# Performance work log

Measured on AMD Instinct MI355X. Metric: run time of the kernel, lower is better.

Reference implementation:

```python
"""One layer of a hybrid bidirectional encoder trunk applied to two request groups that share the same weights.

Layer (post-norm, DeepNorm residual scaling alpha = (2*DEPTH)^(1/4)):
  x <- LN1(alpha*x + 0.5*SwiGLU_1(x))                 (macaron half-step FFN)
  x <- LN2(alpha*x + Mixer(x))                         (parallel gated token mixers)
  x <- LN3(alpha*x + 0.5*SwiGLU_2(x))                 (macaron half-step FFN)
Mixer: one combined input projection whose columns are partitioned into
  windowed GQA (16 q heads, 4 kv heads, head_dim 64, +/-128 window, per-head sink logit, partial rotary)
  bidirectional HGRN2 (8 heads, state 128x128, forward/backward forget gates and lower bounds)
  two per-channel sigmoid merge gates;
each branch is projected to D_MODEL, merged by the gates, then one output projection.
Inputs: x_prompt (BATCH, SEQ, D_MODEL), x_sample (DEC_BATCH, DEC_SEQ, D_MODEL).
Outputs: (y_prompt (BATCH, SEQ, D_MODEL), y_sample (DEC_BATCH, DEC_SEQ, D_MODEL)).
"""
import jax, jax.numpy as jnp
from jax import lax
import numpy as np

D_MODEL = 1024
BATCH = 16
SEQ = 4096
DEPTH = 1
DEC_BATCH = 1
DEC_SEQ = 16384

ATT_HEADS = 16
ATT_KV_HEADS = 4
ATT_HEAD_DIM = 64
ATT_GROUP = ATT_HEADS // ATT_KV_HEADS
WINDOW = 128
ATT_BLOCK = 128
ROT_DIM = ATT_HEAD_DIM // 4
ROPE_THETA = 500000.0
NEG_BIG = -1e30
HG_HEADS = 8
HG_DK = 128
HG_DV = 128
HG_CHUNK = 64
D_FF = 2816
LN_EPS = 1e-5
RMS_EPS = 1e-6
DN_ALPHA = (2.0 * DEPTH) ** 0.25
DN_BETA = (8.0 * DEPTH) ** -0.25
COL_WIDTHS = (ATT_HEADS * ATT_HEAD_DIM, ATT_KV_HEADS * ATT_HEAD_DIM, ATT_KV_HEADS * ATT_HEAD_DIM,
              HG_HEADS * HG_DK, HG_HEADS * HG_DK, HG_HEADS * HG_DK,
              HG_HEADS * HG_DV, HG_HEADS * HG_DV, D_MODEL, D_MODEL)
SPLIT_POINTS = tuple(int(s) for s in np.cumsum(COL_WIDTHS)[:-1])
D_IN_PROJ = int(sum(COL_WIDTHS))


def _layer_norm(x, g, b):
    xf = x.astype(jnp.float32)
    mu = jnp.mean(xf, axis=-1, keepdims=True)
    var = jnp.mean(jnp.square(xf - mu), axis=-1, keepdims=True)
    return ((xf - mu) * lax.rsqrt(var + LN_EPS)).astype(x.dtype) * g + b


def _swiglu(x, w_in, w_out):
    gate, up = jnp.split(x @ w_in, 2, axis=-1)
    return (jax.nn.silu(gate) * up) @ w_out


def _rope_partial(x, pos):
    half = ROT_DIM // 2
    inv = ROPE_THETA ** (-jnp.arange(half, dtype=jnp.float32) / half)
    ang = pos.astype(jnp.float32)[:, None] * inv[None, :]
    cos = jnp.cos(ang)[None, :, None, :].astype(x.dtype)
    sin = jnp.sin(ang)[None, :, None, :].astype(x.dtype)
    x1 = x[..., :half]
    x2 = x[..., half:ROT_DIM]
    return jnp.concatenate([x1 * cos - x2 * sin, x2 * cos + x1 * sin, x[..., ROT_DIM:]], axis=-1)


def _window_attention(q, k, v, sink):
    B, L = q.shape[0], q.shape[1]
    nb = L // ATT_BLOCK
    qb = q.reshape(B, nb, ATT_BLOCK, ATT_KV_HEADS, ATT_GROUP, ATT_HEAD_DIM)
    pad = ((0, 0), (ATT_BLOCK, ATT_BLOCK), (0, 0), (0, 0))
    kb = jnp.pad(k, pad).reshape(B, nb + 2, ATT_BLOCK, ATT_KV_HEADS, ATT_HEAD_DIM)
    vb = jnp.pad(v, pad).reshape(B, nb + 2, ATT_BLOCK, ATT_KV_HEADS, ATT_HEAD_DIM)
    kw = jnp.concatenate([kb[:, :-2], kb[:, 1:-1], kb[:, 2:]], axis=2)
    vw = jnp.concatenate([vb[:, :-2], vb[:, 1:-1], vb[:, 2:]], axis=2)
    qi = jnp.arange(ATT_BLOCK)[:, None]
    kj = jnp.arange(3 * ATT_BLOCK)[None, :] - ATT_BLOCK
    band = jnp.abs(kj - qi) <= WINDOW
    sink_l = sink.astype(jnp.float32).reshape(ATT_KV_HEADS, ATT_GROUP)[None, :, :, None, None]
    scale = ATT_HEAD_DIM ** -0.5

    def one_block(args):
        qn, kn, vn, n = args
        kpos = n * ATT_BLOCK + kj
        valid = band & (kpos >= 0) & (kpos < L)
        s = jnp.einsum('bqkgd,bskd->bkgqs', qn, kn).astype(jnp.float32) * scale
        s = jnp.where(valid, s, NEG_BIG)
        m = jnp.maximum(jnp.max(s, axis=-1, keepdims=True), sink_l)
        e = jnp.exp(s - m)
        p = e / (jnp.sum(e, axis=-1, keepdims=True) + jnp.exp(sink_l - m))
        return jnp.einsum('bkgqs,bskd->bqkgd', p.astype(vn.dtype), vn)

    out = lax.map(one_block, (jnp.swapaxes(qb, 0, 1), jnp.swapaxes(kw, 0, 1),
                              jnp.swapaxes(vw, 0, 1), jnp.arange(nb)))
    return jnp.swapaxes(out, 0, 1).reshape(B, L, ATT_HEADS * ATT_HEAD_DIM)


def _hgrn2_chunk_scan(q, k, v, logf):
    B, H, L, dk = q.shape
    dv = v.shape[-1]
    nc = L // HG_CHUNK
    q = q.reshape(B, H, nc, HG_CHUNK, dk)
    k = k.reshape(B, H, nc, HG_CHUNK, dk)
    v = v.reshape(B, H, nc, HG_CHUNK, dv)
    b = jnp.cumsum(logf.reshape(B, H, nc, HG_CHUNK, dk), axis=3)
    b_last = b[:, :, :, -1:, :]
    q_dec = q * jnp.exp(b)
    k_inv = k * jnp.exp(-b)
    k_end = k * jnp.exp(b_last - b)
    incl = jnp.tril(jnp.ones((HG_CHUNK, HG_CHUNK), dtype=bool))
    a = jnp.where(incl, jnp.einsum('bhnid,bhnjd->bhnij', q_dec, k_inv), 0.0)
    o_intra = jnp.einsum('bhnij,bhnje->bhnie', a, v)
    s_chunk = jnp.einsum('bhncd,bhnce->bhnde', k_end, v)
    decay = jnp.exp(b_last[:, :, :, 0, :])

    def step(s, inp):
        dec, sc = inp
        return dec[..., None] * s + sc, s

    s0 = jnp.zeros((B, H, dk, dv), jnp.float32)
    _, s_prev = lax.scan(step, s0, (jnp.moveaxis(decay, 2, 0), jnp.moveaxis(s_chunk, 2, 0)))
    s_prev = jnp.moveaxis(s_prev, 0, 2)
    o_inter = jnp.einsum('bhncd,bhnde->bhnce', q_dec, s_prev)
    return (o_intra + o_inter).reshape(B, H, L, dv)


def _hgrn2_branch(hq, hf_fwd, hf_bwd, hi, hg, lb_fwd, lb_bwd, norm_g):
    B, L = hq.shape[0], hq.shape[1]

    def heads(t):
        return t.astype(jnp.float32).reshape(B, L, HG_HEADS, -1).transpose(0, 2, 1, 3)

    q = heads(jax.nn.silu(hq))
    v = heads(hi)

    def direction(fz, lb, reverse):
        f = heads(lb + (1.0 - lb) * jax.nn.sigmoid(fz.astype(jnp.float32)))
        qq, kk, vv, lf = q, 1.0 - f, v, jnp.log(f)
        if reverse:
            qq, kk, vv, lf = (jnp.flip(t, axis=2) for t in (qq, kk, vv, lf))
        o = _hgrn2_chunk_scan(qq, kk, vv, lf)
        return jnp.flip(o, axis=2) if reverse else o

    o = direction(hf_fwd, lb_fwd, False) + direction(hf_bwd, lb_bwd, True)
    o = o * lax.rsqrt(jnp.mean(o * o, axis=-1, keepdims=True) + RMS_EPS) * norm_g.astype(jnp.float32)
    o = o.transpose(0, 2, 1, 3).reshape(B, L, HG_HEADS * HG_DV)
    return (o * jax.nn.silu(hg.astype(jnp.float32))).astype(hq.dtype)


def _mixer(x, w_in, sink, lb_fwd, lb_bwd, norm_g, w_o_attn, w_o_hgrn, w_out):
    B, L, _ = x.shape
    aq, ak, av, hq, hff, hfb, hi, hg, ga, gh = jnp.split(x @ w_in, SPLIT_POINTS, axis=-1)
    pos = jnp.arange(L)
    aq = _rope_partial(aq.reshape(B, L, ATT_HEADS, ATT_HEAD_DIM), pos)
    ak = _rope_partial(ak.reshape(B, L, ATT_KV_HEADS, ATT_HEAD_DIM), pos)
    av = av.reshape(B, L, ATT_KV_HEADS, ATT_HEAD_DIM)
    attn = _window_attention(aq, ak, av, sink) @ w_o_attn
    hgrn = _hgrn2_branch(hq, hff, hfb, hi, hg, lb_fwd, lb_bwd, norm_g) @ w_o_hgrn
    merged = jax.nn.sigmoid(ga) * attn + jax.nn.sigmoid(gh) * hgrn
    return merged @ w_out


def setup_inputs(seed: int = 0) -> dict:
    key = jax.random.key(seed)
    ks = jax.random.split(key, 20)
    f32 = jnp.float32
    nrm = lambda k, shape, s: jax.random.normal(k, shape, f32) * s
    return {
        "x_prompt": nrm(ks[0], (BATCH, SEQ, D_MODEL), 1.0),
        "x_sample": nrm(ks[1], (DEC_BATCH, DEC_SEQ, D_MODEL), 1.0),
        "ffn1_w_in": nrm(ks[2], (DEPTH, D_MODEL, 2 * D_FF), D_MODEL ** -0.5),
        "ffn1_w_out": nrm(ks[3], (DEPTH, D_FF, D_MODEL), DN_BETA * D_FF ** -0.5),
        "ln1_g": 1.0 + nrm(ks[4], (DEPTH, D_MODEL), 0.05),
        "ln1_b": nrm(ks[5], (DEPTH, D_MODEL), 0.02),
        "w_in": nrm(ks[6], (DEPTH, D_MODEL, D_IN_PROJ), D_MODEL ** -0.5),
        "attn_sink": nrm(ks[7], (DEPTH, ATT_HEADS), 0.5),
        "hgrn_lb": 1.0 + nrm(ks[8], (2, DEPTH + 1, HG_HEADS * HG_DK), 0.1),
        "hgrn_norm_g": 1.0 + nrm(ks[9], (DEPTH, HG_DV), 0.05),
        "w_o_attn": nrm(ks[10], (DEPTH, ATT_HEADS * ATT_HEAD_DIM, D_MODEL), (ATT_HEADS * ATT_HEAD_DIM) ** -0.5),
        "w_o_hgrn": nrm(ks[11], (DEPTH, HG_HEADS * HG_DV, D_MODEL), (HG_HEADS * HG_DV) ** -0.5),
        "w_out": nrm(ks[12], (DEPTH, D_MODEL, D_MODEL), DN_BETA * D_MODEL ** -0.5),
        "ln2_g": 1.0 + nrm(ks[13], (DEPTH, D_MODEL), 0.05),
        "ln2_b": nrm(ks[14], (DEPTH, D_MODEL), 0.02),
        "ffn2_w_in": nrm(ks[15], (DEPTH, D_MODEL, 2 * D_FF), D_MODEL ** -0.5),
        "ffn2_w_out": nrm(ks[16], (DEPTH, D_FF, D_MODEL), DN_BETA * D_FF ** -0.5),
        "ln3_g": 1.0 + nrm(ks[17], (DEPTH, D_MODEL), 0.05),
        "ln3_b": nrm(ks[18], (DEPTH, D_MODEL), 0.02),
    }


def reference(x_prompt, x_sample, ffn1_w_in, ffn1_w_out, ln1_g, ln1_b, w_in, attn_sink, hgrn_lb,
              hgrn_norm_g, w_o_attn, w_o_hgrn, w_out, ln2_g, ln2_b, ffn2_w_in, ffn2_w_out, ln3_g, ln3_b):
    lb_sched = jnp.cumsum(jax.nn.softmax(hgrn_lb.astype(jnp.float32), axis=1), axis=1)

    def trunk(x):
        for l in range(DEPTH):
            lb_f = lb_sched[0, l].astype(x.dtype)
            lb_b = lb_sched[1, l].astype(x.dtype)
            x = _layer_norm(DN_ALPHA * x + 0.5 * _swiglu(x, ffn1_w_in[l], ffn1_w_out[l]), ln1_g[l], ln1_b[l])
            mix = _mixer(x, w_in[l], attn_sink[l], lb_f, lb_b, hgrn_norm_g[l], w_o_attn[l], w_o_hgrn[l], w_out[l])
            x = _layer_norm(DN_ALPHA * x + mix, ln2_g[l], ln2_b[l])
            x = _layer_norm(DN_ALPHA * x + 0.5 * _swiglu(x, ffn2_w_in[l], ffn2_w_out[l]), ln3_g[l], ln3_b[l])
        return x

    y_prompt = trunk(x_prompt)
    y_sample = trunk(x_sample)
    return (y_prompt, y_sample)
```

## Files before the change

### kernel.hip

```cpp
#include <hip/hip_runtime.h>
#include <hip/hip_cooperative_groups.h>
#include <cstdio>
#include <cstdint>
namespace cg = cooperative_groups;
namespace pg8 {
#define PG8_LAS __attribute__((address_space(3)))
typedef unsigned short bf16_t;
typedef short bf16x8 __attribute__((ext_vector_type(8)));
typedef float f32x4 __attribute__((ext_vector_type(4)));
typedef unsigned u32x4 __attribute__((ext_vector_type(4)));
constexpr int BM = 256, BK = 64, HALF = 128, HTB = HALF * BK * 2  , STAGE_BYTES = 8 * HTB, NXCD = 8, WGM = 8;

__host__ __device__ __forceinline__ int lds_byte(int r, int c) { const int st = (r >> 4) * 2 + (c >> 5), rr = r & 15, cc = c & 31, ob = rr * 64 + cc * 2; return st * 1024 + (ob ^ (((ob >> 9) & 1) << 5)); }
__host__ __device__ __forceinline__ void stage_rc(int b, int& R, int& C) { const int st = b / 1024, sb = b % 1024, swz = sb ^ (((sb >> 9) & 1) << 5); R = (st >> 1) * 16 + swz / 64; C = (st & 1) * 32 + (swz % 64) / 2; }
__host__ __device__ __forceinline__ int perm32(int rho) { const int n = rho >> 4, i = rho & 15; return 8 * (i >> 2) + 4 * n + (i & 3); }

struct Unit { int pm, pn; };
struct Gemm { const bf16_t* A; const bf16_t* Bt; int M, N, K; };

struct StaticOrder {
    int nM, nN, nwg, G, c;
    __host__ __device__ void init(int M, int N, int G_, int c_) { nM = M / BM; nN = N / BM; nwg = nM * nN; G = G_; c = c_; }
    __host__ __device__ bool next(int i, Unit& u) const {
        const long L = (long)i * G + c; if (L >= nwg) return false;
// ... 97 lines not shown
        const bool has_next = S.next(ui + 1, nxt);
        const char* nA = has_next ? (const char*)g.A + (size_t)nxt.pm * tstep : cA; const char* nB = has_next ? (const char*)g.Bt + (size_t)nxt.pn * tstep : cB;
        for (int t = 0; t < nt; t += 2) {
            const bool last = (t == nt - 2);
            const char* a1 = cA + (size_t)(t + 1) * kstep;
            const char* a2 = last ? nA : cA + (size_t)(t + 2) * kstep; const char* b2 = last ? nB : cB + (size_t)(t + 2) * kstep;
            const char* a3 = a2 + kstep; const char* b3 = b2 + kstep;
            if (last && has_next) S.a_ready(nxt);
            if constexpr (SP2) {
            PG8_LDB(B0, 0, 0); PG8_LDB(B1, 0, 1); PG8_SCHED; PG8_LDA(At, 0, 0); PG8_STAGE(PG8_SA(1, 1), a1 + hstep, voffA);
            PG8_WAIT_V(8); PG8_WAIT_L(0); PG8_BAR; PG8_MMA(0, 0, At, B0); PG8_MMA(0, 1, At, B1); PG8_BAR; PG8_SCHED;
            PG8_LDA(At, 0, 1); PG8_STAGE(PG8_SB(0, 0), b2, voffB); PG8_STAGE(PG8_SB(0, 1), b2 + hstep, voffB); PG8_STAGE(PG8_SA(0, 0), a2, voffA);
            PG8_WAIT_V(8); PG8_WAIT_L(0); PG8_BAR; PG8_MMA(1, 0, At, B0); PG8_MMA(1, 1, At, B1); PG8_BAR; PG8_SCHED;
            PG8_LDB(B0, 1, 0); PG8_LDB(B1, 1, 1); PG8_SCHED; PG8_LDA(At, 1, 0); PG8_STAGE(PG8_SA(0, 1), a2 + hstep, voffA);
            PG8_WAIT_V(8); PG8_WAIT_L(0); PG8_BAR; PG8_MMA(0, 0, At, B0); PG8_MMA(0, 1, At, B1); PG8_BAR; PG8_SCHED;
            PG8_LDA(At, 1, 1); PG8_STAGE(PG8_SB(1, 0), b3, voffB); PG8_STAGE(PG8_SB(1, 1), b3 + hstep, voffB); PG8_STAGE(PG8_SA(1, 0), a3, voffA);
            PG8_WAIT_V(8); PG8_WAIT_L(0); PG8_BAR; PG8_MMA(1, 0, At, B0); PG8_MMA(1, 1, At, B1); PG8_BAR; PG8_SCHED;
            } else {
            PG8_LDB(B0, 0, 0); PG8_SCHED; PG8_LDA(At, 0, 0); PG8_STAGE(PG8_SA(1, 1), a1 + hstep, voffA);
            PG8_WAIT_L(8); PG8_BAR; PG8_WAIT_L(0); PG8_MMA(0, 0, At, B0); PG8_BAR; PG8_SCHED;
            PG8_LDB(B1, 0, 1); PG8_STAGE(PG8_SB(0, 0), b2, voffB);
            PG8_BAR; PG8_WAIT_L(0); PG8_MMA(0, 1, At, B1); PG8_BAR;
            PG8_LDA(At, 0, 1); PG8_STAGE(PG8_SA(0, 0), a2, voffA);
            PG8_BAR; PG8_WAIT_L(0); PG8_MMA(1, 0, At, B0); PG8_BAR; PG8_SCHED;
            PG8_STAGE(PG8_SB(0, 1), b2 + hstep, voffB);
            PG8_WAIT_V(6); PG8_BAR; PG8_MMA(1, 1, At, B1); PG8_BAR;
            PG8_LDB(B0, 1, 0); PG8_SCHED; PG8_LDA(At, 1, 0); PG8_STAGE(PG8_SA(0, 1), a2 + hstep, voffA);
            PG8_WAIT_L(8); PG8_BAR; PG8_WAIT_L(0); PG8_MMA(0, 0, At, B0); PG8_BAR; PG8_SCHED;
            PG8_LDB(B1, 1, 1); PG8_STAGE(PG8_SB(1, 0), b3, voffB);
            PG8_BAR; PG8_WAIT_L(0); PG8_MMA(0, 1, At, B1); PG8_BAR;
            PG8_LDA(At, 1, 1); PG8_STAGE(PG8_SA(1, 0), a3, voffA);
            PG8_BAR; PG8_WAIT_L(0); PG8_MMA(1, 0, At, B0); PG8_BAR; PG8_SCHED;
            PG8_STAGE(PG8_SB(1, 1), b3 + hstep, voffB);
            PG8_WAIT_V(6); PG8_BAR; PG8_MMA(1, 1, At, B1); PG8_BAR;
            }
        }
        if constexpr (ALIGN_EPI) { if (wr == 0) PG8_BAR; }
        if constexpr (!Epi::AFTER_DRAIN) { E(acc, cur, wr, wc, fr, fq); S.done(cur); }
        if (!has_next) break;
#pragma unroll
        for (int a = 0; a < 2; ++a)
#pragma unroll
            for (int b = 0; b < 2; ++b)
#pragma unroll
                for (int m = 0; m < 4; ++m)
#pragma unroll
                    for (int n = 0; n < 2; ++n) acc[a][b][m][n] = (f32x4){0.f, 0.f, 0.f, 0.f};
        cur = nxt; cA = nA; cB = nB; ++ui;
        if constexpr (ALIGN_EPI) { if (wr == 1) PG8_BAR; }
    }
    PG8_WAIT_V(0);
    if constexpr (!ALIGN_EPI) { if (wr == 0) PG8_BAR; }
    PG8_BAR;
    if constexpr (Epi::AFTER_DRAIN) { E.fused(acc, cur, wr, wc, fr, fq, lds, wid, lane); S.done(cur); }
#undef PG8_SA
#undef PG8_SB
#undef PG8_STAGE
#undef PG8_LDA
#undef PG8_LDB
#undef PG8_MMA
#undef PG8_WAIT_V
#undef PG8_WAIT_L
#undef PG8_BAR
#undef PG8_SCHED
}
}

#define LAS __attribute__((address_space(3)))
typedef unsigned short bf16_t;
typedef float f32x4 __attribute__((ext_vector_type(4)));
typedef short bf16x8 __attribute__((ext_vector_type(8)));
typedef unsigned u32x4 __attribute__((ext_vector_type(4)));
typedef unsigned u32x2 __attribute__((ext_vector_type(2)));

constexpr int NWAVES = 8, NTHR = 512;
constexpr int DM = 1024, DFF = 2816, DPROJ = 8704;
constexpr int M_PROMPT = 65536, M_ALL = 81920, GROWS = 16384, NGROUPS = 5;
constexpr int C_AQ = 0, C_AK = 1024, C_AV = 1280, C_HQ = 1536, C_HFF = 2560, C_HFB = 3584, C_HI = 4608, C_HG = 5632, C_GA = 6656, C_GH = 7680;
constexpr float LN_EPS = 1e-5f, RMS_EPS = 1e-6f;
constexpr float DN_ALPHA = 1.189207115002721f;

constexpr size_t MiB = 1u << 20;
constexpr size_t WS_W1IN = 0, WS_W1OUT = 11 * MiB, WS_WIN = 17 * MiB, WS_WOA = 34 * MiB, WS_WOH = 36 * MiB, WS_WOUT = 38 * MiB, WS_W2IN = 40 * MiB, WS_W2OUT = 51 * MiB;
constexpr size_t WS_XB = 64 * MiB;
constexpr size_t WS_H = 224 * MiB;
constexpr size_t WS_PROJ = 224 * MiB;
constexpr size_t WS_ATTO = 496 * MiB;
constexpr size_t WS_HGG = 528 * MiB;
constexpr size_t WS_SLOC = 560 * MiB;
constexpr size_t WS_DLOG = 592 * MiB;
constexpr size_t WS_OF = 594 * MiB;
constexpr size_t WS_OB = 658 * MiB;
constexpr size_t WS_T1 = 722 * MiB;
constexpr size_t WS_MRG = 786 * MiB;
constexpr size_t WS_END = 818 * MiB;
constexpr int LDS_BYTES = 147456;

struct Params { const float* in[19]; float* out; unsigned char* ws; };

__device__ __forceinline__ unsigned f2bf(float f) { unsigned u = __builtin_bit_cast(unsigned, f); return (u + 0x7fffu + ((u >> 16) & 1u)) >> 16; }
__device__ __forceinline__ unsigned pk2(float lo, float hi) { return f2bf(lo) | (f2bf(hi) << 16); }
__device__ __forceinline__ float bf2f(unsigned h) { return __builtin_bit_cast(float, h << 16); }
__device__ __forceinline__ float bflo(unsigned w) { return __builtin_bit_cast(float, w << 16); }
__device__ __forceinline__ float bfhi(unsigned w) { return __builtin_bit_cast(float, w & 0xffff0000u); }
__device__ __forceinline__ float sigmoidf_(float x) { return __builtin_amdgcn_rcpf(1.0f + __expf(-x)); }
__device__ __forceinline__ float siluf_(float x) { return x * sigmoidf_(x); }
__device__ __forceinline__ float wave_sum(float v) {
#pragma unroll
    for (int o = 1; o < 64; o <<= 1) v += __shfl_xor(v, o);
    return v;
}

namespace pg8 {
struct EpiSwiGLU {
    static constexpr bool PERM = true, AFTER_DRAIN = false;
    bf16_t* H; int ldh;
    __device__ __forceinline__ void operator()(const f32x4 (&acc)[2][2][4][2], const Unit& u, int wr, int wc, int fr, int fq) const {
        const int row0 = u.pm * BM + wr * 64 + fr, col0 = u.pn * 128 + wc * 32 + 8 * fq;
#pragma unroll
        for (int ai = 0; ai < 2; ++ai)
#pragma unroll
            for (int m = 0; m < 4; ++m) {
                bf16_t* rowp = H + (size_t)(row0 + ai * HALF + m * 16) * ldh + col0;
                float v[8];
#pragma unroll
                for (int n = 0; n < 2; ++n)
#pragma unroll
                    for (int e = 0; e < 4; ++e) { const float g = acc[ai][0][m][n][e], up = acc[ai][1][m][n][e]; v[n * 4 + e] = g * __builtin_amdgcn_rcpf(1.0f + __expf(-g)) * up; }
                u32x4 w; w.x = cvt_pk_bf16(v[0], v[1]); w.y = cvt_pk_bf16(v[2], v[3]); w.z = cvt_pk_bf16(v[4], v[5]); w.w = cvt_pk_bf16(v[6], v[7]);
                *(u32x4*)rowp = w;
            }
    }
};
struct EpiResid {
    static constexpr bool PERM = false, AFTER_DRAIN = false;
    const float* base0; const float* base1; int split; float* out; float alpha, scale;
    __device__ __forceinline__ void operator()(const f32x4 (&acc)[2][2][4][2], const Unit& u, int wr, int wc, int fr, int fq) const {
        const int row0 = u.pm * BM + wr * 64 + fr, col0 = u.pn * BM + wc * 32 + 4 * fq;
#pragma unroll
        for (int ai = 0; ai < 2; ++ai)
#pragma unroll
            for (int m = 0; m < 4; ++m) {
                const int r = row0 + ai * HALF + m * 16;
                const float* b = (r < split) ? base0 + (size_t)r * 1024 : base1 + (size_t)(r - split) * 1024;
                float* o = out + (size_t)r * 1024;
#pragma unroll
                for (int bj = 0; bj < 2; ++bj)
#pragma unroll
                    for (int n = 0; n < 2; ++n) { const int c = col0 + bj * HALF + n * 16; const f32x4 bs = *(const f32x4*)(b + c);
                        *(f32x4*)(o + c) = bs * alpha + acc[ai][bj][m][n] * scale; }
            }
    }
};
template <bool SECOND> struct EpiGate {
    static constexpr bool PERM = true, AFTER_DRAIN = false;
    const bf16_t* gate; int ldg; float* t1; bf16_t* mrg;
    __device__ __forceinline__ void operator()(const f32x4 (&acc)[2][2][4][2], const Unit& u, int wr, int wc, int fr, int fq) const {
        const int row0 = u.pm * BM + wr * 64 + fr, col0 = u.pn * BM + wc * 32 + 8 * fq;
#pragma unroll
        for (int ai = 0; ai < 2; ++ai)
#pragma unroll
            for (int m = 0; m < 4; ++m) {
                const int r = row0 + ai * HALF + m * 16;
#pragma unroll
                for (int bj = 0; bj < 2; ++bj) {
                    const int c = col0 + bj * HALF;
                    const u32x4 gw = *(const u32x4*)(gate + (size_t)r * ldg + c);
                    float g[8] = {bflo(gw.x), bfhi(gw.x), bflo(gw.y), bfhi(gw.y), bflo(gw.z), bfhi(gw.z), bflo(gw.w), bfhi(gw.w)};
                    float v[8];
#pragma unroll
                    for (int n = 0; n < 2; ++n)
#pragma unroll
                        for (int e = 0; e < 4; ++e) v[n * 4 + e] = __builtin_amdgcn_rcpf(1.0f + __expf(-g[n * 4 + e])) * acc[ai][bj][m][n][e];
                    float* tp = t1 + (size_t)r * 1024 + c;
                    if (!SECOND) { *(f32x4*)tp = (f32x4){v[0], v[1], v[2], v[3]}; *(f32x4*)(tp + 4) = (f32x4){v[4], v[5], v[6], v[7]}; }
                    else { const f32x4 a = *(const f32x4*)tp, b = *(const f32x4*)(tp + 4);
                        u32x4 w; w.x = cvt_pk_bf16(v[0] + a[0], v[1] + a[1]); w.y = cvt_pk_bf16(v[2] + a[2], v[3] + a[3]); w.z = cvt_pk_bf16(v[4] + b[0], v[5] + b[1]); w.w = cvt_pk_bf16(v[6] + b[2], v[7] + b[3]);
                        *(u32x4*)(mrg + (size_t)r * 1024 + c) = w; }
                }
            }
    }
};
}

__device__ __forceinline__ void p0_transpose_item(const float* W, int K, int N, bf16_t* WT, bool swiglu, LAS float* scr, int item, int lane) {
    const int nblk = N / 32, kb = item / nblk, nb = item % nblk, k0 = 64 * kb, n0 = 32 * nb;
    int r0 = n0;
    if (swiglu) { const int isup = n0 >= DFF ? 1 : 0, j = n0 - isup * DFF; r0 = 256 * (j >> 7) + 128 * isup + (j & 127); }
#pragma unroll 8
    for (int i = 0; i < 32; ++i) { const int kk = 2 * i + (lane >> 5); scr[kk * 33 + (lane & 31)] = W[(size_t)(k0 + kk) * N + n0 + (lane & 31)]; }
    asm volatile("s_waitcnt lgkmcnt(0)" ::: "memory");
    const int c = lane & 7;
#pragma unroll
// ... 263 lines not shown
                float* dst = (dir ? ob : of) + (size_t)tok * DM + head * 128 + 4 * fq;
#pragma unroll
                for (int d4 = 0; d4 < 4; ++d4) {
                    const int dt = 4 * dh + d4;
                    f32x4 o = (f32x4){0.f, 0.f, 0.f, 0.f};
#pragma unroll
                    for (int jc = 0; jc < 2; ++jc) {
                        const u32x2 v0 = *(const LAS u32x2*)(VT + (16 * dt + fr) * TS + (32 * jc + 4 * fq) * 2), v1 = *(const LAS u32x2*)(VT + (16 * dt + fr) * TS + (32 * jc + 16 + 4 * fq) * 2);
                        u32x4 vw; vw.x = v0.x; vw.y = v0.y; vw.z = v1.x; vw.w = v1.y;
                        o = __builtin_amdgcn_mfma_f32_16x16x32_bf16(__builtin_bit_cast(bf16x8, vw), pa[jc], o, 0, 0, 0);
                    }
#pragma unroll
                    for (int cc = 0; cc < 4; ++cc) { const bf16x8 sf = *(const LAS bf16x8*)(ST + (16 * dt + fr) * SS + (32 * cc + 8 * fq) * 2); o = __builtin_amdgcn_mfma_f32_16x16x32_bf16(sf, qf[cc], o, 0, 0, 0); }
                    *(f32x4*)(dst + 16 * dt) = o;
                }
                __syncthreads();
            }
            bf16x8 vf[2];
#pragma unroll
            for (int tc = 0; tc < 2; ++tc) vf[tc] = *(const LAS bf16x8*)(VT + (16 * wid + fr) * TS + (32 * tc + 8 * fq) * 2);
#pragma unroll
            for (int kt = 0; kt < 8; ++kt) {
                const f32x4 bl4 = *(const LAS f32x4*)(BL + 16 * kt + 4 * fq);
                f32x4 a = S[kt];
                a[0] *= __expf(bl4[0]); a[1] *= __expf(bl4[1]); a[2] *= __expf(bl4[2]); a[3] *= __expf(bl4[3]);
#pragma unroll
                for (int tc = 0; tc < 2; ++tc) { const bf16x8 kef = *(const LAS bf16x8*)(KE + (16 * kt + fr) * TS + (32 * tc + 8 * fq) * 2); a = __builtin_amdgcn_mfma_f32_16x16x32_bf16(kef, vf[tc], a, 0, 0, 0); }
                S[kt] = a;
                if (OUT) { u32x2 w; w.x = pk2(a[0], a[1]); w.y = pk2(a[2], a[3]); *(LAS u32x2*)(ST + (16 * wid + fr) * SS + (16 * kt + 4 * fq) * 2) = w; }
            }
        }
        if (!OUT) {
            float* sp = sloc + (size_t)item * 16384 + (16 * wid + fr) * 128 + 4 * fq;
#pragma unroll
            for (int kt = 0; kt < 8; ++kt) *(f32x4*)(sp + 16 * kt) = S[kt];
            if (tq == 0) dlog[item * 128 + ch] = dsum;
        }
    }
}

__device__ __forceinline__ void hgrn_chain_phase(float* sloc, const float* dlog, int L, int gtid, int NT) {
    const int nseg = L / 512, nseq = GROWS / L, nchain = nseq * 16;
    const int total = nchain * 4096;
    for (int idx = gtid; idx < total; idx += NT) {
        const int chain = idx >> 12, e4 = idx & 4095;
        const int sq = chain >> 4, hd = chain & 15, dir = hd & 1;
        const int dk = (e4 * 4) & 127;
        f32x4 run = (f32x4){0.f, 0.f, 0.f, 0.f};
        for (int s = 0; s < nseg; ++s) {
            const int seg = sq * nseg + (dir ? nseg - 1 - s : s);
            const int item = seg * 16 + hd;
            f32x4* sp = (f32x4*)(sloc + (size_t)item * 16384) + e4;
            const f32x4 tmp = *sp;
            const f32x4 dl = *(const f32x4*)(dlog + item * 128 + dk);
            *sp = run;
            run[0] = __expf(dl[0]) * run[0] + tmp[0]; run[1] = __expf(dl[1]) * run[1] + tmp[1]; run[2] = __expf(dl[2]) * run[2] + tmp[2]; run[3] = __expf(dl[3]) * run[3] + tmp[3];
        }
    }
}

__device__ __forceinline__ void hgrn_combine_phase(const float* of, const float* ob, const bf16_t* proj, const float* normg, bf16_t* hgg, int gw, int NGW, int lane) {
    float ng[16];
#pragma unroll
    for (int e = 0; e < 16; ++e) ng[e] = normg[(lane & 7) * 16 + e];
    for (int t = gw; t < GROWS; t += NGW) {
        const f32x4* a = (const f32x4*)(of + (size_t)t * DM + lane * 16);
        const f32x4* b = (const f32x4*)(ob + (size_t)t * DM + lane * 16);
        float o[16]; float ss = 0.f;
#pragma unroll
        for (int j = 0; j < 4; ++j) { const f32x4 x = a[j] + b[j]; o[4 * j] = x[0]; o[4 * j + 1] = x[1]; o[4 * j + 2] = x[2]; o[4 * j + 3] = x[3]; ss += (x[0] * x[0] + x[1] * x[1]) + (x[2] * x[2] + x[3] * x[3]); }
        ss += __shfl_xor(ss, 1); ss += __shfl_xor(ss, 2); ss += __shfl_xor(ss, 4);
        const float r = 1.0f / sqrtf(ss * (1.0f / 128.0f) + RMS_EPS);
        const u32x4* gp = (const u32x4*)(proj + (size_t)t * DPROJ + C_HG + lane * 16);
        const u32x4 g0 = gp[0], g1 = gp[1];
        const unsigned gwd[8] = {g0.x, g0.y, g0.z, g0.w, g1.x, g1.y, g1.z, g1.w};
        unsigned w[8];
#pragma unroll
        for (int j = 0; j < 8; ++j) { const float v0 = o[2 * j] * r * ng[2 * j] * siluf_(bflo(gwd[j])), v1 = o[2 * j + 1] * r * ng[2 * j + 1] * siluf_(bfhi(gwd[j])); w[j] = pk2(v0, v1); }
        u32x4* dp = (u32x4*)(hgg + (size_t)t * DM + lane * 16);
        dp[0] = (u32x4){w[0], w[1], w[2], w[3]}; dp[1] = (u32x4){w[4], w[5], w[6], w[7]};
    }
}

__global__ void __launch_bounds__(NTHR, 2) fwd_megakernel(Params p_unused) {
    typedef const volatile Params __attribute__((address_space(4))) * KParamsPtr;
    KParamsPtr pp = (KParamsPtr)__builtin_amdgcn_kernarg_segment_ptr();
#define PIN(i) ((const float*)pp->in[i])
#define WSP(off) ((unsigned char*)pp->ws + (off))
    extern __shared__ __attribute__((aligned(16))) unsigned char lds_raw[];
    cg::grid_group grid = cg::this_grid();
    LAS unsigned char* lds = (LAS unsigned char*)lds_raw;
    const int G = gridDim.x, NGW = G * NWAVES;
#define PHASE_VARS int tid = threadIdx.x, bid = blockIdx.x; asm volatile("" : "+v"(tid)); asm volatile("" : "+s"(bid)); const int lane = tid & 63, wid = __builtin_amdgcn_readfirstlane(tid >> 6), gw = bid * NWAVES + wid; (void)lane; (void)gw;
#define xb ((bf16_t*)WSP(WS_XB))
#define hb ((bf16_t*)WSP(WS_H))
#define xres ((float*)pp->out)

    { PHASE_VARS Params p; for (int i = 0; i < 19; ++i) p.in[i] = PIN(i); p.out = (float*)pp->out; p.ws = WSP(0); prologue_phase(p, lds, gw, NGW, wid, lane); }
    grid.sync();

    {
        PHASE_VARS pg8::Gemm g{xb, (const bf16_t*)(WSP(0) + WS_W1IN), M_ALL, 2 * DFF, DM}; pg8::StaticOrder S; S.init(M_ALL, 2 * DFF, G, bid);
        pg8::EpiSwiGLU E{hb, DFF};
        pg8::gemm_phase<pg8::EpiSwiGLU, pg8::StaticOrder, true, true>(lds, g, S, E, tid);
    }
    grid.sync();
    {
        PHASE_VARS pg8::Gemm g{hb, (const bf16_t*)(WSP(0) + WS_W1OUT), M_ALL, DM, DFF}; pg8::StaticOrder S; S.init(M_ALL, DM, G, bid);
        pg8::EpiResid E{PIN(0), PIN(1), M_PROMPT, xres, DN_ALPHA, 0.5f};
        pg8::gemm_phase<pg8::EpiResid, pg8::StaticOrder, true, true>(lds, g, S, E, tid);
    }
    grid.sync();
    { PHASE_VARS ln_phase(xres, xres, xb, PIN(4), PIN(5), gw, NGW, lane); }
    grid.sync();

#define proj ((bf16_t*)WSP(WS_PROJ))
#define atto ((bf16_t*)WSP(WS_ATTO))
#define hgg ((bf16_t*)WSP(WS_HGG))
#define sloc ((float*)WSP(WS_SLOC))
#define dlog ((float*)WSP(WS_DLOG))
#define of ((float*)WSP(WS_OF))
#define ob ((float*)WSP(WS_OB))
#define t1 ((float*)WSP(WS_T1))
#define mrg ((bf16_t*)WSP(WS_MRG))
    for (int grp = 0; grp < NGROUPS; ++grp) {
        const int L = (grp < 4) ? 4096 : 16384;
        const size_t r0 = (size_t)grp * GROWS;
        {
            PHASE_VARS pg8::Gemm g{xb + r0 * DM, (const bf16_t*)(WSP(0) + WS_WIN), GROWS, DPROJ, DM}; pg8::StaticOrder S; S.init(GROWS, DPROJ, G, bid);
            pg8::EpiBf16<0> E{proj, DPROJ, nullptr, 0, 0, 1.f};
            pg8::gemm_phase<pg8::EpiBf16<0>, pg8::StaticOrder, true, true>(lds, g, S, E, tid);
        }
        grid.sync();
        { PHASE_VARS attn_phase(lds, proj, atto, PIN(7), L, bid, G, tid); }
        { PHASE_VARS hgrn_phase<false>(lds, proj, PIN(8), sloc, dlog, of, ob, bid, G, tid); }
        grid.sync();
        { PHASE_VARS hgrn_chain_phase(sloc, dlog, L, bid * NTHR + tid, G * NTHR); }
        grid.sync();
        { PHASE_VARS hgrn_phase<true>(lds, proj, PIN(8), sloc, dlog, of, ob, bid, G, tid); }
        grid.sync();
        { PHASE_VARS hgrn_combine_phase(of, ob, proj, PIN(9), hgg, gw, NGW, lane); }
        grid.sync();
        {
            PHASE_VARS pg8::Gemm g{atto, (const bf16_t*)(WSP(0) + WS_WOA), GROWS, DM, DM}; pg8::StaticOrder S; S.init(GROWS, DM, G, bid);
            pg8::EpiGate<false> E{proj + C_GA, DPROJ, t1, mrg};
            pg8::gemm_phase<pg8::EpiGate<false>, pg8::StaticOrder, true, true>(lds, g, S, E, tid);
        }
        grid.sync();
        {
            PHASE_VARS pg8::Gemm g{hgg, (const bf16_t*)(WSP(0) + WS_WOH), GROWS, DM, DM}; pg8::StaticOrder S; S.init(GROWS, DM, G, bid);
            pg8::EpiGate<true> E{proj + C_GH, DPROJ, t1, mrg};
            pg8::gemm_phase<pg8::EpiGate<true>, pg8::StaticOrder, true, true>(lds, g, S, E, tid);
        }
        grid.sync();
        {
            PHASE_VARS pg8::Gemm g{mrg, (const bf16_t*)(WSP(0) + WS_WOUT), GROWS, DM, DM}; pg8::StaticOrder S; S.init(GROWS, DM, G, bid);
            pg8::EpiResid E{xres + r0 * DM, xres + r0 * DM, 1 << 30, xres + r0 * DM, DN_ALPHA, 1.0f};
            pg8::gemm_phase<pg8::EpiResid, pg8::StaticOrder, true, true>(lds, g, S, E, tid);
        }
        grid.sync();
    }
    { PHASE_VARS ln_phase(xres, xres, xb, PIN(13), PIN(14), gw, NGW, lane); }
    grid.sync();

    {
        PHASE_VARS pg8::Gemm g{xb, (const bf16_t*)(WSP(0) + WS_W2IN), M_ALL, 2 * DFF, DM}; pg8::StaticOrder S; S.init(M_ALL, 2 * DFF, G, bid);
        pg8::EpiSwiGLU E{hb, DFF};
        pg8::gemm_phase<pg8::EpiSwiGLU, pg8::StaticOrder, true, true>(lds, g, S, E, tid);
    }
    grid.sync();
    {
        PHASE_VARS pg8::Gemm g{hb, (const bf16_t*)(WSP(0) + WS_W2OUT), M_ALL, DM, DFF}; pg8::StaticOrder S; S.init(M_ALL, DM, G, bid);
        pg8::EpiResid E{xres, xres, 1 << 30, xres, DN_ALPHA, 0.5f};
        pg8::gemm_phase<pg8::EpiResid, pg8::StaticOrder, true, true>(lds, g, S, E, tid);
    }
    grid.sync();
    { PHASE_VARS ln_phase(xres, xres, nullptr, PIN(17), PIN(18), gw, NGW, lane); }
}

extern "C" void kernel_launch(void* const* d_in, const int* in_sizes, int n_in, void* d_out, int out_size, void* d_ws, size_t ws_size, hipStream_t stream) {
    static int grid = 0;
    if (grid == 0) {
        if (n_in != 19 || out_size != M_ALL * DM || ws_size < WS_END) { fprintf(stderr, "kernel_launch: unexpected shapes (n_in %d out %d ws %zu)\n", n_in, out_size, ws_size); grid = -1; return; }
        int dev = 0, cus = 0, per_cu = 0;
        hipGetDevice(&dev);
        hipDeviceGetAttribute(&cus, hipDeviceAttributeMultiprocessorCount, dev);
        if (hipFuncSetAttribute((const void*)fwd_megakernel, hipFuncAttributeMaxDynamicSharedMemorySize, LDS_BYTES) != hipSuccess) { fprintf(stderr, "kernel_launch: hipFuncSetAttribute failed\n"); grid = -1; return; }
        if (hipOccupancyMaxActiveBlocksPerMultiprocessor(&per_cu, (const void*)fwd_megakernel, NTHR, LDS_BYTES) != hipSuccess || per_cu < 1) { fprintf(stderr, "kernel_launch: occupancy query gives %d\n", per_cu); per_cu = 1; }
        (void)hipGetLastError();
        grid = cus * 1;
        fprintf(stderr, "kernel_launch: grid %d (cus %d, per_cu %d)\n", grid, cus, per_cu);
    }
    if (grid < 0) return;
    Params p{};
    for (int i = 0; i < 19; ++i) p.in[i] = (const float*)d_in[i];
    p.out = (float*)d_out; p.ws = (unsigned char*)d_ws;
    void* args[] = {&p};
    hipError_t e = hipLaunchCooperativeKernel((const void*)fwd_megakernel, dim3(grid), dim3(NTHR), args, LDS_BYTES, stream);
    if (e != hipSuccess) fprintf(stderr, "cooperative launch failed: %s (grid %d)\n", hipGetErrorString(e), grid);
}
```

Before: 8.385 ms.

## Replace cooperative grid.sync with hierarchical per-XCD atomic barrier

Adds a two-level grid barrier in which blocks first arrive on a counter for their own XCD. The last arrival per XCD then joins a top-level counter, and a generation word releases the waiting blocks. All grid.sync calls after the prologue are replaced with this barrier, and the barrier words are cleared with a memset before each launch. The aim is to cut the cost of cross-die atomic contention at the many phase boundaries, at the price of custom memory-ordering logic, timeout escape paths and an extra memset. REPEAT macros are also added, defaulting to 1, so individual phases can be repeated for profiling.

```diff
diff --git a/kernel.hip b/kernel.hip
--- a/kernel.hip
+++ b/kernel.hip
@@ -203,6 +203,7 @@
 
 constexpr size_t MiB = 1u << 20;
 constexpr size_t WS_W1IN = 0, WS_W1OUT = 11 * MiB, WS_WIN = 17 * MiB, WS_WOA = 34 * MiB, WS_WOH = 36 * MiB, WS_WOUT = 38 * MiB, WS_W2IN = 40 * MiB, WS_W2OUT = 51 * MiB;
+constexpr size_t WS_BAR = 60 * MiB;
 constexpr size_t WS_XB = 64 * MiB;
 constexpr size_t WS_H = 224 * MiB;
 constexpr size_t WS_PROJ = 224 * MiB;
@@ -230,6 +231,74 @@
 #pragma unroll
     for (int o = 1; o < 64; o <<= 1) v += __shfl_xor(v, o);
     return v;
+}
+
+#define XB_TMO      128
+#define XB_XCNT(j)  (256  + 64 * (j))
+#define XB_XSUB(j)  (1280 + 64 * (j))
+#define XB_XGEN(j)  (2304 + 64 * (j))
+#define XB_TOP      3328
+#define XB_TOPGEN   3392
+#define XCD_BAR_WORDS 3456
+#define XB_SPIN_CAP (1u << 18)
+
+__device__ __forceinline__ unsigned xb_ld(unsigned* p)              { return __hip_atomic_load(p, __ATOMIC_RELAXED, __HIP_MEMORY_SCOPE_AGENT); }
+__device__ __forceinline__ unsigned xb_add(unsigned* p, unsigned v) { return __hip_atomic_fetch_add(p, v, __ATOMIC_RELAXED, __HIP_MEMORY_SCOPE_AGENT); }
+__device__ __forceinline__ unsigned xb_xcc_id() { return (unsigned)__builtin_amdgcn_s_getreg((3 << 11) | 20) & 0xFu; }
+#define XB_SPIN(cond, bar) do { unsigned _sp = 0; while (cond) { __builtin_amdgcn_s_sleep(1); \
+    if ((++_sp & 255u) == 0u) { if (xb_ld(&(bar)[XB_TMO])) break; if (_sp > XB_SPIN_CAP) { atomicAdd(&(bar)[XB_TMO], 1u); break; } } } } while (0)
+
+struct XcdBarrier {
+    unsigned* bar; unsigned x;
+    volatile LAS unsigned* st;
+};
+
+__device__ __forceinline__ XcdBarrier xcd_barrier_post(unsigned* bar, volatile LAS unsigned* st) {
+    XcdBarrier b; b.bar = bar; b.x = xb_xcc_id(); b.st = st;
+    if (threadIdx.x == 0) (void)xb_add(&bar[XB_XCNT(b.x)], 1u);
+    return b;
+}
+__device__ __forceinline__ void xcd_barrier_complete(unsigned* bar, unsigned x, unsigned& nloc, unsigned& nx) {
+    const unsigned G = gridDim.x * gridDim.y * gridDim.z;
+    unsigned sum, cnt, mine, sp = 0u;
+    for (;;) {
+        sum = 0u; cnt = 0u; mine = 0u;
+#pragma unroll
+        for (unsigned j = 0; j < 16; ++j) { const unsigned c = xb_ld(&bar[XB_XCNT(j)]); sum += c; cnt += (c > 0u) ? 1u : 0u; mine = (j == x) ? c : mine; }
+        if (sum == G) break;
+        __builtin_amdgcn_s_sleep(1);
+        if ((++sp & 255u) == 0u) { if (xb_ld(&bar[XB_TMO])) break; if (sp > XB_SPIN_CAP) { atomicAdd(&bar[XB_TMO], 1u); break; } }
+    }
+    nloc = mine > 0u ? mine : 1u; nx = cnt > 0u ? cnt : 1u;
+}
+
+__device__ __forceinline__ void xcd_barrier(const XcdBarrier& b) {
+    asm volatile("s_waitcnt vmcnt(0)" ::: "memory");
+    __syncthreads();
+    if (threadIdx.x == 0) {
+        unsigned* bar = b.bar;
+        __builtin_amdgcn_s_waitcnt(0);
+        unsigned nloc = b.st[0], nx = b.st[1];
+        if (nloc == 0u) { xcd_barrier_complete(bar, b.x, nloc, nx); b.st[0] = nloc; b.st[1] = nx; }
+        const unsigned old = xb_add(&bar[XB_XSUB(b.x)], 1u);
+        const unsigned gen = old / nloc;
+        if (old + 1u == (gen + 1u) * nloc) {
+            __builtin_amdgcn_fence(__ATOMIC_RELEASE, "agent");
+            asm volatile("s_waitcnt vmcnt(0)" ::: "memory");
+            const unsigned og = xb_add(&bar[XB_TOP], 1u);
+            const unsigned tg = og / nx;
+            if (og + 1u == (tg + 1u) * nx) xb_add(&bar[XB_TOPGEN], 1u);
+            else XB_SPIN(xb_ld(&bar[XB_TOPGEN]) == tg, bar);
+            __builtin_amdgcn_fence(__ATOMIC_ACQUIRE, "agent");
+            xb_add(&bar[XB_XGEN(b.x)], 1u);
+            asm volatile("s_waitcnt vmcnt(0)" ::: "memory");
+        } else {
+            XB_SPIN(xb_ld(&bar[XB_XGEN(b.x)]) == gen, bar);
+            __builtin_amdgcn_fence(__ATOMIC_ACQUIRE, "agent");
+            asm volatile("s_waitcnt vmcnt(0)" ::: "memory");
+        }
+    }
+    __syncthreads();
 }
 
 namespace pg8 {
@@ -659,6 +728,16 @@
     }
 }
 
+#ifndef REP_GEMM
+#define REP_GEMM 1
+#endif
+#ifndef REP_ATTN
+#define REP_ATTN 1
+#endif
+#ifndef REP_HG
+#define REP_HG 1
+#endif
+#define REPEAT(n) for (int rep_ = 0; rep_ < (n); ++rep_)
 __global__ void __launch_bounds__(NTHR, 2) fwd_megakernel(Params p_unused) {
     typedef const volatile Params __attribute__((address_space(4))) * KParamsPtr;
     KParamsPtr pp = (KParamsPtr)__builtin_amdgcn_kernarg_segment_ptr();
@@ -668,29 +747,15 @@
     cg::grid_group grid = cg::this_grid();
     LAS unsigned char* lds = (LAS unsigned char*)lds_raw;
     const int G = gridDim.x, NGW = G * NWAVES;
+    volatile LAS unsigned* bar_st = (volatile LAS unsigned*)(lds + 131072 + 512);
+    if (threadIdx.x < 4) bar_st[threadIdx.x] = 0u;
+    __syncthreads();
+    { XcdBarrier b0 = xcd_barrier_post((unsigned*)WSP(WS_BAR), bar_st); (void)b0; }
+#define GSYNC() do { XcdBarrier b_; b_.bar = (unsigned*)WSP(WS_BAR); b_.x = xb_xcc_id(); b_.st = bar_st; xcd_barrier(b_); } while (0)
 #define PHASE_VARS int tid = threadIdx.x, bid = blockIdx.x; asm volatile("" : "+v"(tid)); asm volatile("" : "+s"(bid)); const int lane = tid & 63, wid = __builtin_amdgcn_readfirstlane(tid >> 6), gw = bid * NWAVES + wid; (void)lane; (void)gw;
 #define xb ((bf16_t*)WSP(WS_XB))
 #define hb ((bf16_t*)WSP(WS_H))
 #define xres ((float*)pp->out)
-
-    { PHASE_VARS Params p; for (int i = 0; i < 19; ++i) p.in[i] = PIN(i); p.out = (float*)pp->out; p.ws = WSP(0); prologue_phase(p, lds, gw, NGW, wid, lane); }
-    grid.sync();
-
-    {
-        PHASE_VARS pg8::Gemm g{xb, (const bf16_t*)(WSP(0) + WS_W1IN), M_ALL, 2 * DFF, DM}; pg8::StaticOrder S; S.init(M_ALL, 2 * DFF, G, bid);
-        pg8::EpiSwiGLU E{hb, DFF};
-        pg8::gemm_phase<pg8::EpiSwiGLU, pg8::StaticOrder, true, true>(lds, g, S, E, tid);
-    }
-    grid.sync();
-    {
-        PHASE_VARS pg8::Gemm g{hb, (const bf16_t*)(WSP(0) + WS_W1OUT), M_ALL, DM, DFF}; pg8::StaticOrder S; S.init(M_ALL, DM, G, bid);
-        pg8::EpiResid E{PIN(0), PIN(1), M_PROMPT, xres, DN_ALPHA, 0.5f};
-        pg8::gemm_phase<pg8::EpiResid, pg8::StaticOrder, true, true>(lds, g, S, E, tid);
-    }
-    grid.sync();
-    { PHASE_VARS ln_phase(xres, xres, xb, PIN(4), PIN(5), gw, NGW, lane); }
-    grid.sync();
-
 #define proj ((bf16_t*)WSP(WS_PROJ))
 #define atto ((bf16_t*)WSP(WS_ATTO))
 #define hgg ((bf16_t*)WSP(WS_HGG))
@@ -700,58 +765,78 @@
 #define ob ((float*)WSP(WS_OB))
 #define t1 ((float*)WSP(WS_T1))
 #define mrg ((bf16_t*)WSP(WS_MRG))
+#define WPTR(off) ((const bf16_t*)WSP(off))
+
+    { PHASE_VARS Params p; for (int i = 0; i < 19; ++i) p.in[i] = PIN(i); p.out = (float*)pp->out; p.ws = WSP(0); prologue_phase(p, lds, gw, NGW, wid, lane); }
+    grid.sync();
+
+    REPEAT(REP_GEMM) {
+        PHASE_VARS pg8::Gemm g{xb, WPTR(WS_W1IN), M_ALL, 2 * DFF, DM}; pg8::StaticOrder S; S.init(M_ALL, 2 * DFF, G, bid);
+        pg8::EpiSwiGLU E{hb, DFF};
+        pg8::gemm_phase<pg8::EpiSwiGLU, pg8::StaticOrder, true, true>(lds, g, S, E, tid);
+    }
+    GSYNC();
+    REPEAT(REP_GEMM) {
+        PHASE_VARS pg8::Gemm g{hb, WPTR(WS_W1OUT), M_ALL, DM, DFF}; pg8::StaticOrder S; S.init(M_ALL, DM, G, bid);
+        pg8::EpiResid E{PIN(0), PIN(1), M_PROMPT, xres, DN_ALPHA, 0.5f};
+        pg8::gemm_phase<pg8::EpiResid, pg8::StaticOrder, true, true>(lds, g, S, E, tid);
+    }
+    GSYNC();
+    { PHASE_VARS ln_phase(xres, xres, xb, PIN(4), PIN(5), gw, NGW, lane); }
+    GSYNC();
+
     for (int grp = 0; grp < NGROUPS; ++grp) {
         const int L = (grp < 4) ? 4096 : 16384;
         const size_t r0 = (size_t)grp * GROWS;
-        {
-            PHASE_VARS pg8::Gemm g{xb + r0 * DM, (const bf16_t*)(WSP(0) + WS_WIN), GROWS, DPROJ, DM}; pg8::StaticOrder S; S.init(GROWS, DPROJ, G, bid);
+        REPEAT(REP_GEMM) {
+            PHASE_VARS pg8::Gemm g{xb + r0 * DM, WPTR(WS_WIN), GROWS, DPROJ, DM}; pg8::StaticOrder S; S.init(GROWS, DPROJ, G, bid);
             pg8::EpiBf16<0> E{proj, DPROJ, nullptr, 0, 0, 1.f};
             pg8::gemm_phase<pg8::EpiBf16<0>, pg8::StaticOrder, true, true>(lds, g, S, E, tid);
         }
-        grid.sync();
-        { PHASE_VARS attn_phase(lds, proj, atto, PIN(7), L, bid, G, tid); }
-        { PHASE_VARS hgrn_phase<false>(lds, proj, PIN(8), sloc, dlog, of, ob, bid, G, tid); }
-        grid.sync();
+        GSYNC();
+        REPEAT(REP_ATTN) { PHASE_VARS attn_phase(lds, proj, atto, PIN(7), L, bid, G, tid); }
+        REPEAT(REP_HG) { PHASE_VARS hgrn_phase<false>(lds, proj, PIN(8), sloc, dlog, of, ob, bid, G, tid); }
+        GSYNC();
         { PHASE_VARS hgrn_chain_phase(sloc, dlog, L, bid * NTHR + tid, G * NTHR); }
-        grid.sync();
-        { PHASE_VARS hgrn_phase<true>(lds, proj, PIN(8), sloc, dlog, of, ob, bid, G, tid); }
-        grid.sync();
-        { PHASE_VARS hgrn_combine_phase(of, ob, proj, PIN(9), hgg, gw, NGW, lane); }
-        grid.sync();
-        {
-            PHASE_VARS pg8::Gemm g{atto, (const bf16_t*)(WSP(0) + WS_WOA), GROWS, DM, DM}; pg8::StaticOrder S; S.init(GROWS, DM, G, bid);
+        GSYNC();
+        REPEAT(REP_HG) { PHASE_VARS hgrn_phase<true>(lds, proj, PIN(8), sloc, dlog, of, ob, bid, G, tid); }
+        GSYNC();
+        REPEAT(REP_HG) { PHASE_VARS hgrn_combine_phase(of, ob, proj, PIN(9), hgg, gw, NGW, lane); }
+        GSYNC();
+        REPEAT(REP_GEMM) {
+            PHASE_VARS pg8::Gemm g{atto, WPTR(WS_WOA), GROWS, DM, DM}; pg8::StaticOrder S; S.init(GROWS, DM, G, bid);
             pg8::EpiGate<false> E{proj + C_GA, DPROJ, t1, mrg};
             pg8::gemm_phase<pg8::EpiGate<false>, pg8::StaticOrder, true, true>(lds, g, S, E, tid);
         }
-        grid.sync();
-        {
-            PHASE_VARS pg8::Gemm g{hgg, (const bf16_t*)(WSP(0) + WS_WOH), GROWS, DM, DM}; pg8::StaticOrder S; S.init(GROWS, DM, G, bid);
+        GSYNC();
+        REPEAT(REP_GEMM) {
+            PHASE_VARS pg8::Gemm g{hgg, WPTR(WS_WOH), GROWS, DM, DM}; pg8::StaticOrder S; S.init(GROWS, DM, G, bid);
             pg8::EpiGate<true> E{proj + C_GH, DPROJ, t1, mrg};
             pg8::gemm_phase<pg8::EpiGate<true>, pg8::StaticOrder, true, true>(lds, g, S, E, tid);
         }
-        grid.sync();
+        GSYNC();
         {
-            PHASE_VARS pg8::Gemm g{mrg, (const bf16_t*)(WSP(0) + WS_WOUT), GROWS, DM, DM}; pg8::StaticOrder S; S.init(GROWS, DM, G, bid);
+            PHASE_VARS pg8::Gemm g{mrg, WPTR(WS_WOUT), GROWS, DM, DM}; pg8::StaticOrder S; S.init(GROWS, DM, G, bid);
             pg8::EpiResid E{xres + r0 * DM, xres + r0 * DM, 1 << 30, xres + r0 * DM, DN_ALPHA, 1.0f};
             pg8::gemm_phase<pg8::EpiResid, pg8::StaticOrder, true, true>(lds, g, S, E, tid);
         }
-        grid.sync();
+        GSYNC();
     }
     { PHASE_VARS ln_phase(xres, xres, xb, PIN(13), PIN(14), gw, NGW, lane); }
-    grid.sync();
-
-    {
-        PHASE_VARS pg8::Gemm g{xb, (const bf16_t*)(WSP(0) + WS_W2IN), M_ALL, 2 * DFF, DM}; pg8::StaticOrder S; S.init(M_ALL, 2 * DFF, G, bid);
+    GSYNC();
+
+    REPEAT(REP_GEMM) {
+        PHASE_VARS pg8::Gemm g{xb, WPTR(WS_W2IN), M_ALL, 2 * DFF, DM}; pg8::StaticOrder S; S.init(M_ALL, 2 * DFF, G, bid);
         pg8::EpiSwiGLU E{hb, DFF};
         pg8::gemm_phase<pg8::EpiSwiGLU, pg8::StaticOrder, true, true>(lds, g, S, E, tid);
     }
-    grid.sync();
+    GSYNC();
     {
-        PHASE_VARS pg8::Gemm g{hb, (const bf16_t*)(WSP(0) + WS_W2OUT), M_ALL, DM, DFF}; pg8::StaticOrder S; S.init(M_ALL, DM, G, bid);
+        PHASE_VARS pg8::Gemm g{hb, WPTR(WS_W2OUT), M_ALL, DM, DFF}; pg8::StaticOrder S; S.init(M_ALL, DM, G, bid);
         pg8::EpiResid E{xres, xres, 1 << 30, xres, DN_ALPHA, 0.5f};
         pg8::gemm_phase<pg8::EpiResid, pg8::StaticOrder, true, true>(lds, g, S, E, tid);
     }
-    grid.sync();
+    GSYNC();
     { PHASE_VARS ln_phase(xres, xres, nullptr, PIN(17), PIN(18), gw, NGW, lane); }
 }
 
@@ -772,6 +857,7 @@
     Params p{};
     for (int i = 0; i < 19; ++i) p.in[i] = (const float*)d_in[i];
     p.out = (float*)d_out; p.ws = (unsigned char*)d_ws;
+    if (hipMemsetAsync((char*)d_ws + WS_BAR, 0, XCD_BAR_WORDS * 4, stream) != hipSuccess) { fprintf(stderr, "kernel_launch: memset failed\n"); return; }
     void* args[] = {&p};
     hipError_t e = hipLaunchCooperativeKernel((const void*)fwd_megakernel, dim3(grid), dim3(NTHR), args, LDS_BYTES, stream);
     if (e != hipSuccess) fprintf(stderr, "cooperative launch failed: %s (grid %d)\n", hipGetErrorString(e), grid);
```

Result: faster. 7.478 ms (-10.8%).
